# Optimization experiments

Measured on AMD Instinct MI355X. Metric: run time of the kernel, lower is better.

Reference implementation:

```python
"""Hybrid bidirectional encoder trunk (2 layers), applied to two request groups with shared weights.

Per layer (pre-RMSNorm, plain residual adds):
  h = RMSNorm(x)
  z = h @ w_in  -> [pool 512 | ret q 512 | ret k 512 | ret v 1024 | ret swish gate 1024 | branch gates 2*D]
  branch A: multi-scale centred mean pooling (windows 2,4,8,16 over 4 channel groups, cumulative-sum form)
            minus token, per-group linear map, per-channel scale, then projected 512 -> D
  branch B: bidirectional multi-scale retention (4 heads, chunkwise recurrent form, forward + backward scans
            with separate learned decays), per-head group norm, swish gate, then projected 1024 -> D
  merge: sigmoid(gate_A) * A + sigmoid(gate_B) * B, then one output projection D -> D, residual add
  SwiGLU FFN (pre-RMSNorm), residual add
  per-layer input embedding: (p[i] @ w_ple_proj) * sigmoid(RMSNorm(x) @ w_ple_gate), residual add
Final RMSNorm.

Inputs : x_prompt (BATCH, SEQ, D), x_sample (DEC_BATCH, DEC_SEQ, D),
         p_prompt (DEPTH, BATCH, SEQ, 256), p_sample (DEPTH, DEC_BATCH, DEC_SEQ, 256), weights.
Outputs: (y_prompt (BATCH, SEQ, D), y_sample (DEC_BATCH, DEC_SEQ, D)).
"""
import jax, jax.numpy as jnp
from jax import lax

D_MODEL = 1024
BATCH = 1
SEQ = 16384
DEPTH = 2
DEC_BATCH = 2
DEC_SEQ = 16384

PLE_DIM = 256
POOL_GROUPS = 4
POOL_GROUP_DIM = D_MODEL // 8
POOL_WIDTH = POOL_GROUPS * POOL_GROUP_DIM
POOL_WINDOWS = (2, 4, 8, 16)
RET_HEADS = 4
RET_DK = D_MODEL // 8
RET_DV = 2 * RET_DK
RET_QK_WIDTH = RET_HEADS * RET_DK
RET_V_WIDTH = RET_HEADS * RET_DV
N_BRANCHES = 2
CHUNK = 128
D_FF = -(-8 * D_MODEL // (3 * 256)) * 256
IN_WIDTH = POOL_WIDTH + 2 * RET_QK_WIDTH + 2 * RET_V_WIDTH + N_BRANCHES * D_MODEL
IN_SPLITS = (POOL_WIDTH,
             POOL_WIDTH + RET_QK_WIDTH,
             POOL_WIDTH + 2 * RET_QK_WIDTH,
             POOL_WIDTH + 2 * RET_QK_WIDTH + RET_V_WIDTH,
             POOL_WIDTH + 2 * RET_QK_WIDTH + 2 * RET_V_WIDTH)
ROPE_BASE = 10000.0
RMS_EPS = 1e-6
GN_EPS = 1e-5


def rmsnorm(x, g):
    xf = x.astype(jnp.float32)
    y = xf * lax.rsqrt(jnp.mean(xf * xf, axis=-1, keepdims=True) + RMS_EPS)
    return (y * g.astype(jnp.float32)).astype(x.dtype)


def rotary(x, pos):
    half = x.shape[-1] // 2
    inv = 1.0 / (ROPE_BASE ** (jnp.arange(half, dtype=jnp.float32) / half))
    ang = pos.astype(jnp.float32)[:, None] * inv[None, :]
    cos = jnp.cos(ang)[None, :, None, :]
    sin = jnp.sin(ang)[None, :, None, :]
    x1, x2 = x[..., :half], x[..., half:]
    return jnp.concatenate([x1 * cos - x2 * sin, x1 * sin + x2 * cos], axis=-1)


def pool_mixer(xa, pool_w, pool_scale):
    B, L, _ = xa.shape
    xf = xa.astype(jnp.float32)
    cs = jnp.concatenate([jnp.zeros((B, 1, POOL_WIDTH), jnp.float32),
                          lax.cumsum(xf, axis=1)], axis=1)
    t = jnp.arange(L)
    outs = []
    for g, w in enumerate(POOL_WINDOWS):
        sl = slice(g * POOL_GROUP_DIM, (g + 1) * POOL_GROUP_DIM)
        lo = jnp.clip(t - w // 2, 0, L)
        hi = jnp.clip(t + w // 2, 0, L)
        csg = cs[..., sl]
        cnt = (hi - lo).astype(jnp.float32)[None, :, None]
        mean = (jnp.take(csg, hi, axis=1) - jnp.take(csg, lo, axis=1)) / cnt
        outs.append(jnp.einsum('blc,cd->bld', mean - xf[..., sl], pool_w[g].astype(jnp.float32)))
    y = jnp.concatenate(outs, axis=-1) * pool_scale.astype(jnp.float32)
    return y.astype(xa.dtype)


def retention_direction(q, k, v, log_g, inclusive):
    B, L, H, _ = q.shape
    N = L // CHUNK
    idx = jnp.arange(CHUNK, dtype=jnp.float32)
    diff = idx[:, None] - idx[None, :]
    mask = (diff >= 0) if inclusive else (diff > 0)
    dmask = jnp.where(mask[None], jnp.exp(log_g[:, None, None] * jnp.maximum(diff, 0.0)[None]), 0.0)
    q_decay = jnp.exp((idx[:, None] + 1.0) * log_g[None, :])[..., None]
    k_decay = jnp.exp((CHUNK - 1.0 - idx)[:, None] * log_g[None, :])[..., None]
    chunk_decay = jnp.exp(CHUNK * log_g)[None, :, None, None]

    def to_chunks(a):
        return a.reshape(B, N, CHUNK, H, a.shape[-1]).transpose(1, 0, 2, 3, 4)

    def step(S, inp):
        qc, kc, vc = inp
        scores = jnp.einsum('bihd,bjhd->bhij', qc, kc) * dmask[None]
        intra = jnp.einsum('bhij,bjhe->bihe', scores, vc)
        inter = jnp.einsum('bihd,bhde->bihe', qc * q_decay, S)
        S = S * chunk_decay + jnp.einsum('bjhd,bjhe->bhde', kc * k_decay, vc)
        return S, intra + inter

    S0 = jnp.zeros((B, H, q.shape[-1], v.shape[-1]), jnp.float32)
    _, ys = lax.scan(step, S0, (to_chunks(q), to_chunks(k), to_chunks(v)))
    return ys.transpose(1, 0, 2, 3, 4).reshape(B, L, H, v.shape[-1])


def retention_mixer(xq, xk, xv, xg, decay_logit):
    B, L, _ = xq.shape
    pos = jnp.arange(L)
    q = rotary(xq.astype(jnp.float32).reshape(B, L, RET_HEADS, RET_DK), pos)
    k = rotary(xk.astype(jnp.float32).reshape(B, L, RET_HEADS, RET_DK), pos) * (RET_DK ** -0.5)
    v = xv.astype(jnp.float32).reshape(B, L, RET_HEADS, RET_DV)
    log_g = jax.nn.log_sigmoid(decay_logit.astype(jnp.float32))
    fwd = retention_direction(q, k, v, log_g[0], True)
    bwd = jnp.flip(retention_direction(jnp.flip(q, 1), jnp.flip(k, 1), jnp.flip(v, 1), log_g[1], False), 1)
    y = fwd + bwd
    mu = jnp.mean(y, axis=-1, keepdims=True)
    yc = y - mu
    yn = yc * lax.rsqrt(jnp.mean(yc * yc, axis=-1, keepdims=True) + GN_EPS)
    out = yn.reshape(B, L, RET_V_WIDTH) * jax.nn.silu(xg.astype(jnp.float32))
    return out.astype(xq.dtype)


def layer(x, p_i, g_mix, w_in, pool_w, pool_scale, decay_logit, w_pool_out, w_ret_out, w_o,
          g_ffn, w_ffn_in, w_ffn_out, g_ple, w_ple_gate, w_ple_proj):
    B, L, D = x.shape
    h = rmsnorm(x, g_mix)
    z = jnp.einsum('bld,de->ble', h, w_in)
    xa, xq, xk, xv, xg, zgate = jnp.split(z, list(IN_SPLITS), axis=-1)
    a = jnp.einsum('blc,cd->bld', pool_mixer(xa, pool_w, pool_scale), w_pool_out)
    r = jnp.einsum('blc,cd->bld', retention_mixer(xq, xk, xv, xg, decay_logit), w_ret_out)
    gates = jax.nn.sigmoid(zgate.astype(jnp.float32)).reshape(B, L, N_BRANCHES, D).astype(x.dtype)
    merged = gates[:, :, 0, :] * a + gates[:, :, 1, :] * r
    x = x + jnp.einsum('bld,de->ble', merged, w_o)
    h2 = rmsnorm(x, g_ffn)
    gt, up = jnp.split(jnp.einsum('bld,df->blf', h2, w_ffn_in), 2, axis=-1)
    x = x + jnp.einsum('blf,fd->bld', jax.nn.silu(gt) * up, w_ffn_out)
    ple_gate = jax.nn.sigmoid(jnp.einsum('bld,de->ble', rmsnorm(x, g_ple), w_ple_gate).astype(jnp.float32)).astype(x.dtype)
    x = x + jnp.einsum('blp,pd->bld', p_i, w_ple_proj) * ple_gate
    return x


def trunk(x, p, g_mix, w_in, pool_w, pool_scale, decay_logit, w_pool_out, w_ret_out, w_o,
          g_ffn, w_ffn_in, w_ffn_out, g_ple, w_ple_gate, w_ple_proj, g_final):
    for i in range(DEPTH):
        x = layer(x, p[i], g_mix[i], w_in[i], pool_w[i], pool_scale[i], decay_logit[i],
                  w_pool_out[i], w_ret_out[i], w_o[i], g_ffn[i], w_ffn_in[i], w_ffn_out[i],
                  g_ple[i], w_ple_gate[i], w_ple_proj[i])
    return rmsnorm(x, g_final)


def setup_inputs(seed: int = 0) -> dict:
    key = jax.random.key(seed)
    ks = jax.random.split(key, 24)
    f32 = jnp.float32

    def nrm(k, shape, fan_in, scale=1.0):
        return jax.random.normal(k, shape, f32) * (scale * fan_in ** -0.5)

    def gain(k, shape):
        return 1.0 + 0.02 * jax.random.normal(k, shape, f32)

    base_logit = jnp.log(2.0 ** (5.0 + jnp.arange(RET_HEADS, dtype=f32)) - 1.0)
    decay_logit = base_logit[None, None, :] + 0.1 * jax.random.normal(ks[6], (DEPTH, 2, RET_HEADS), f32)
    return {
        "x_prompt": jax.random.normal(ks[0], (BATCH, SEQ, D_MODEL), f32),
        "x_sample": jax.random.normal(ks[1], (DEC_BATCH, DEC_SEQ, D_MODEL), f32),
        "p_prompt": jax.random.normal(ks[2], (DEPTH, BATCH, SEQ, PLE_DIM), f32),
        "p_sample": jax.random.normal(ks[3], (DEPTH, DEC_BATCH, DEC_SEQ, PLE_DIM), f32),
        "g_mix": gain(ks[4], (DEPTH, D_MODEL)),
        "w_in": nrm(ks[5], (DEPTH, D_MODEL, IN_WIDTH), D_MODEL),
        "pool_w": nrm(ks[7], (DEPTH, POOL_GROUPS, POOL_GROUP_DIM, POOL_GROUP_DIM), POOL_GROUP_DIM),
        "pool_scale": gain(ks[8], (DEPTH, POOL_WIDTH)),
        "decay_logit": decay_logit,
        "w_pool_out": nrm(ks[9], (DEPTH, POOL_WIDTH, D_MODEL), POOL_WIDTH),
        "w_ret_out": nrm(ks[10], (DEPTH, RET_V_WIDTH, D_MODEL), RET_V_WIDTH),
        "w_o": nrm(ks[11], (DEPTH, D_MODEL, D_MODEL), D_MODEL, 0.5),
        "g_ffn": gain(ks[12], (DEPTH, D_MODEL)),
        "w_ffn_in": nrm(ks[13], (DEPTH, D_MODEL, 2 * D_FF), D_MODEL),
        "w_ffn_out": nrm(ks[14], (DEPTH, D_FF, D_MODEL), D_FF, 0.5),
        "g_ple": gain(ks[15], (DEPTH, D_MODEL)),
        "w_ple_gate": nrm(ks[16], (DEPTH, D_MODEL, D_MODEL), D_MODEL),
        "w_ple_proj": nrm(ks[17], (DEPTH, PLE_DIM, D_MODEL), PLE_DIM, 0.5),
        "g_final": gain(ks[18], (D_MODEL,)),
    }


def reference(x_prompt, x_sample, p_prompt, p_sample, g_mix, w_in, pool_w, pool_scale, decay_logit,
              w_pool_out, w_ret_out, w_o, g_ffn, w_ffn_in, w_ffn_out, g_ple, w_ple_gate, w_ple_proj,
              g_final):
    y_prompt = trunk(x_prompt, p_prompt, g_mix, w_in, pool_w, pool_scale, decay_logit, w_pool_out,
                     w_ret_out, w_o, g_ffn, w_ffn_in, w_ffn_out, g_ple, w_ple_gate, w_ple_proj, g_final)
    y_sample = trunk(x_sample, p_sample, g_mix, w_in, pool_w, pool_scale, decay_logit, w_pool_out,
                     w_ret_out, w_o, g_ffn, w_ffn_in, w_ffn_out, g_ple, w_ple_gate, w_ple_proj, g_final)
    return (y_prompt, y_sample)
```

## Files before the change

kernel.hip:

```cpp
#include <hip/hip_runtime.h>
#include <hip/hip_cooperative_groups.h>
#include <cstdio>
namespace cg = cooperative_groups;

#ifndef SLOW_TR
#define SLOW_TR 0
#endif
#ifndef REP_MASK
#define REP_MASK 0
#endif
#ifndef MULTI_LAUNCH
#define MULTI_LAUNCH 0
#endif

#define LAS __attribute__((address_space(3)))
typedef unsigned short bf16_t;
typedef short bf16x8 __attribute__((ext_vector_type(8)));
typedef short s16x4 __attribute__((ext_vector_type(4)));
typedef float f32x4 __attribute__((ext_vector_type(4)));
typedef unsigned u32x4 __attribute__((ext_vector_type(4)));
typedef unsigned u32x2 __attribute__((ext_vector_type(2)));

constexpr int SEQ = 16384, DM = 1024, INW = 5632, DFF = 2816, PLE = 256;
constexpr int NPH = 58;
constexpr size_t W_IN = 0, W_PO = W_IN + (size_t)INW * DM * 2, W_RO = W_PO + (size_t)DM * 512 * 2, W_O = W_RO + (size_t)DM * DM * 2,
                 W_FFI = W_O + (size_t)DM * DM * 2, W_FFO = W_FFI + (size_t)INW * DM * 2, W_PG = W_FFO + (size_t)DM * DFF * 2,
                 W_PP = W_PG + (size_t)DM * DM * 2, W_PW = W_PP + (size_t)DM * PLE * 2, W_LAYER = W_PW + (size_t)4 * 128 * 128 * 2;
constexpr size_t WS_W = 0, WS_COS = WS_W + 2 * W_LAYER, WS_SIN = WS_COS + (size_t)SEQ * 64 * 4, WS_XB = WS_SIN + (size_t)SEQ * 64 * 4,
                 WS_SS = WS_XB + 2 * (size_t)SEQ * DM * 2, WS_Z = WS_SS + 2 * (size_t)SEQ * 16 * 4, WS_KV = WS_Z + (size_t)SEQ * INW * 2,
                 WS_PA = WS_KV + (size_t)128 * 4 * 2 * 256 * 128 * 2, WS_RG = WS_PA + (size_t)SEQ * 512 * 2, WS_PB = WS_RG + (size_t)SEQ * DM * 2,
                 WS_END = WS_PB + 2 * (size_t)SEQ * PLE * 2;
constexpr size_t WS_PROJ = WS_END + 16384, WS_END2 = WS_PROJ + (size_t)SEQ * DM * 2;
constexpr int LDS_BYTES = 147456;

typedef float f32x2_t __attribute__((ext_vector_type(2)));
typedef __bf16 bf16x2_t __attribute__((ext_vector_type(2)));
__device__ __forceinline__ unsigned cvt_pk_bf16(float lo, float hi) { const f32x2_t v = {lo, hi}; return __builtin_bit_cast(unsigned, __builtin_convertvector(v, bf16x2_t)); }
__device__ __forceinline__ float bf_lo(unsigned u) { return __uint_as_float(u << 16); }
__device__ __forceinline__ float bf_hi(unsigned u) { return __uint_as_float(u & 0xffff0000u); }
__device__ __forceinline__ float sigmoid_f(float x) { return __builtin_amdgcn_rcpf(1.0f + __expf(-x)); }
__device__ __forceinline__ float sigmoid_sc(float v, float nrl) { return __builtin_amdgcn_rcpf(1.0f + __builtin_amdgcn_exp2f(v * nrl)); }
__device__ __forceinline__ float silu_f(float x) { return x * sigmoid_f(x); }
__device__ __forceinline__ u32x2 pack4(f32x4 v) { u32x2 w; w.x = cvt_pk_bf16(v[0], v[1]); w.y = cvt_pk_bf16(v[2], v[3]); return w; }
__device__ __forceinline__ u32x4 pack8(f32x4 a, f32x4 b) { u32x4 w; w.x = cvt_pk_bf16(a[0], a[1]); w.y = cvt_pk_bf16(a[2], a[3]); w.z = cvt_pk_bf16(b[0], b[1]); w.w = cvt_pk_bf16(b[2], b[3]); return w; }
__device__ __forceinline__ f32x4 unpack_lo4(u32x4 w) { return (f32x4){bf_lo(w.x), bf_hi(w.x), bf_lo(w.y), bf_hi(w.y)}; }
__device__ __forceinline__ f32x4 unpack_hi4(u32x4 w) { return (f32x4){bf_lo(w.z), bf_hi(w.z), bf_lo(w.w), bf_hi(w.w)}; }
__device__ __forceinline__ f32x4 unpack4(u32x2 w) { return (f32x4){bf_lo(w.x), bf_hi(w.x), bf_lo(w.y), bf_hi(w.y)}; }
__device__ __forceinline__ float log2g(const float* logit) {
    const float x = *logit, u = __expf(-x);
    float l = u * (1.f - u * (0.5f - u * (0.33333334f - u * (0.25f - u * (0.2f - u * 0.16666667f)))));
    if (u > 0.0625f) l = __logf(1.0f + u);
    return -l * 1.4426950408889634f;
}
__device__ __forceinline__ float rstd_from_ss(const float* ss) {
    const f32x4* sp = (const f32x4*)ss; const f32x4 a = sp[0], b = sp[1], c = sp[2], d = sp[3];
    const f32x4 t = (a + b) + (c + d); const float s = (t[0] + t[1]) + (t[2] + t[3]);
    return __builtin_amdgcn_rsqf(s * (1.0f / 1024.0f) + 1e-6f);
}

__device__ __forceinline__ float shx(float v, int lane, int m) { return __int_as_float(__builtin_amdgcn_ds_bpermute((lane ^ m) << 2, __float_as_int(v))); }
__device__ __forceinline__ int lane_now() { int l; asm volatile("v_mbcnt_lo_u32_b32 %0, -1, 0\n\tv_mbcnt_hi_u32_b32 %0, -1, %0" : "=v"(l)); return l; }
namespace pg8 {
constexpr int BM = 256, BK = 64, HALF = 128, HTB = HALF * BK * 2, STAGE_BYTES = 8 * HTB, NXCD = 8, WGM = 8;
__host__ __device__ __forceinline__ int lds_byte(int r, int c) { const int st = (r >> 4) * 2 + (c >> 5), rr = r & 15, cc = c & 31, ob = rr * 64 + cc * 2; return st * 1024 + (ob ^ (((ob >> 9) & 1) << 5)); }
__host__ __device__ __forceinline__ void stage_rc(int b, int& R, int& C) { const int st = b / 1024, sb = b % 1024, swz = sb ^ (((sb >> 9) & 1) << 5); R = (st >> 1) * 16 + swz / 64; C = (st & 1) * 32 + (swz % 64) / 2; }
// ... 80 lines not shown
        }
        E(acc, cur, wr, wc, fr, fq);
        if (!has_next) break;
#pragma unroll
        for (int a = 0; a < 2; ++a)
#pragma unroll
            for (int b = 0; b < 2; ++b)
#pragma unroll
                for (int m = 0; m < 4; ++m)
#pragma unroll
                    for (int n = 0; n < 2; ++n) acc[a][b][m][n] = (f32x4){0.f, 0.f, 0.f, 0.f};
        cur = nxt; cA = nA; cB = nB; ++ui;
    }
    PG8_WAIT_V(0);
    if (wr == 0) PG8_BAR;
    PG8_BAR;
#undef PG8_SA
#undef PG8_SB
#undef PG8_STAGE
#undef PG8_LDA
#undef PG8_LDB
#undef PG8_MMA
#undef PG8_WAIT_V
#undef PG8_WAIT_L
#undef PG8_BAR
#undef PG8_SCHED
}
}
using pg8::Unit;

__device__ __forceinline__ void load_rstd8(const float* SS, int row0, int fr, int fq, float (&rstd)[8]) {
    const int ln = fq * 16 + fr;
    f32x4 q[8];
    const float* p0 = SS + (size_t)row0 * 16 + fq * 4;
#pragma unroll
    for (int i = 0; i < 8; ++i) q[i] = *(const f32x4*)(p0 + ((i >> 2) * 128 + (i & 3) * 16) * 16);
#pragma unroll
    for (int i = 0; i < 8; ++i) { float s = (q[i][0] + q[i][1]) + (q[i][2] + q[i][3]); s += shx(s, ln, 16); s += shx(s, ln, 32); rstd[i] = __builtin_amdgcn_rsqf(s * (1.0f / 1024.0f) + 1e-6f); }
}

struct EpiZ {
    static constexpr bool PERM = true;
    bf16_t* Z; const float* SS; const float* COS; const float* SIN;
    __device__ __forceinline__ void operator()(const f32x4 (&acc)[2][2][4][2], const Unit& u, int wr, int wc, int fr, int fq) const {
        { const int l_ = lane_now(); fr = l_ & 15; fq = l_ >> 4; }
        const int row0 = u.pm * 256 + wr * 64 + fr, pn = u.pn, colw = wc * 32 + 8 * fq;
        float rs[8]; load_rstd8(SS, row0, fr, fq, rs);
#pragma unroll
        for (int ai = 0; ai < 2; ++ai)
#pragma unroll
            for (int m = 0; m < 4; ++m) {
                const int row = row0 + ai * 128 + m * 16;
                const float rstd = rs[ai * 4 + m];
                bf16_t* rowp = Z + (size_t)row * INW + pn * 256 + colw;
                if (pn >= 2 && pn < 6) {
                    const int i1 = 16 * wc + 4 * fq;
                    const f32x4 cs = *(const f32x4*)(COS + (size_t)row * 64 + i1), sn = *(const f32x4*)(SIN + (size_t)row * 64 + i1);
                    const float sc = rstd * (pn >= 4 ? 0.08838834764831845f : 1.0f);
#pragma unroll
                    for (int bj = 0; bj < 2; ++bj) {
                        const f32x4 x1 = acc[ai][bj][m][0] * sc, x2 = acc[ai][bj][m][1] * sc;
                        const f32x4 o1 = x1 * cs - x2 * sn, o2 = x1 * sn + x2 * cs;
                        *(u32x4*)(rowp + bj * 128) = pack8(o1, o2);
                    }
                } else {
#pragma unroll
                    for (int bj = 0; bj < 2; ++bj) {
                        f32x4 v0 = acc[ai][bj][m][0], v1 = acc[ai][bj][m][1];
                        const float nrl = rstd * -1.4426950408889634f;
// ... 78 lines not shown
            }
        }
    }
};
template <bool MUL, bool SRC32> struct EpiResid {
    static constexpr bool PERM = true;
    const float* x32; const bf16_t* xb; bf16_t* XBo; float* SSo; const bf16_t* T;
    __device__ __forceinline__ void operator()(const f32x4 (&acc)[2][2][4][2], const Unit& u, int wr, int wc, int fr, int fq) const {
        { const int l_ = lane_now(); fr = l_ & 15; fq = l_ >> 4; }
        const int row0 = u.pm * 256 + wr * 64 + fr, col0 = u.pn * 256 + wc * 32 + 8 * fq;
        constexpr int NB = SRC32 ? 4 : (MUL ? 2 : 1), RG_PER = 8 / NB;
#pragma unroll
        for (int b = 0; b < NB; ++b) {
            f32x4 xr[RG_PER][2][2]; u32x4 xw[RG_PER][2], tw[RG_PER][2];
#pragma unroll
            for (int q = 0; q < RG_PER; ++q)
#pragma unroll
                for (int bj = 0; bj < 2; ++bj) {
                    const int rg = b * RG_PER + q;
                    const size_t off = (size_t)(row0 + (rg >> 2) * 128 + (rg & 3) * 16) * DM + col0 + bj * 128;
                    if (SRC32) { xr[q][bj][0] = *(const f32x4*)(x32 + off); xr[q][bj][1] = *(const f32x4*)(x32 + off + 4); } else xw[q][bj] = *(const u32x4*)(xb + off);
                    if (MUL) tw[q][bj] = *(const u32x4*)(T + off);
                }
#pragma unroll
            for (int q = 0; q < RG_PER; ++q) {
                const int rg = b * RG_PER + q, ai = rg >> 2, m = rg & 3, row = row0 + ai * 128 + m * 16;
                float ss = 0.f;
#pragma unroll
                for (int bj = 0; bj < 2; ++bj) {
                    const size_t off = (size_t)row * DM + col0 + bj * 128;
                    f32x4 v0 = acc[ai][bj][m][0], v1 = acc[ai][bj][m][1];
                    if (MUL) { v0 = v0 * unpack_lo4(tw[q][bj]); v1 = v1 * unpack_hi4(tw[q][bj]); }
                    if (SRC32) { v0 = v0 + xr[q][bj][0]; v1 = v1 + xr[q][bj][1]; } else { v0 = v0 + unpack_lo4(xw[q][bj]); v1 = v1 + unpack_hi4(xw[q][bj]); }
                    *(u32x4*)(XBo + off) = pack8(v0, v1);
                    ss += (v0[0] * v0[0] + v0[1] * v0[1]) + (v0[2] * v0[2] + v0[3] * v0[3]) + (v1[0] * v1[0] + v1[1] * v1[1]) + (v1[2] * v1[2] + v1[3] * v1[3]);
                }
                { const int ln = fq * 16 + fr; ss += shx(ss, ln, 16); ss += shx(ss, ln, 32); }
                if (fq == 0) SSo[(size_t)row * 16 + u.pn * 4 + wc] = ss;
            }
            asm volatile("" ::: "memory");
        }
    }
};

struct EpiStore {
    static constexpr bool PERM = true;
    bf16_t* O;
    __device__ __forceinline__ void operator()(const f32x4 (&acc)[2][2][4][2], const Unit& u, int wr, int wc, int fr, int fq) const {
        { const int l_ = lane_now(); fr = l_ & 15; fq = l_ >> 4; }
        const int row0 = u.pm * 256 + wr * 64 + fr, col0 = u.pn * 256 + wc * 32 + 8 * fq;
#pragma unroll
        for (int ai = 0; ai < 2; ++ai)
#pragma unroll
            for (int m = 0; m < 4; ++m)
#pragma unroll
                for (int bj = 0; bj < 2; ++bj)
                    *(u32x4*)(O + (size_t)(row0 + ai * 128 + m * 16) * DM + col0 + bj * 128) = pack8(acc[ai][bj][m][0], acc[ai][bj][m][1]);
    }
};
struct EpiPle {
    static constexpr bool PERM = true;
    const bf16_t* xb; bf16_t* XBo; float* SSo; const bf16_t* PJ; const float* SS;
    __device__ __forceinline__ void operator()(const f32x4 (&acc)[2][2][4][2], const Unit& u, int wr, int wc, int fr, int fq) const {
        { const int l_ = lane_now(); fr = l_ & 15; fq = l_ >> 4; }
        const int row0 = u.pm * 256 + wr * 64 + fr, col0 = u.pn * 256 + wc * 32 + 8 * fq;
        float rs[8]; load_rstd8(SS, row0, fr, fq, rs);
#pragma unroll
        for (int b = 0; b < 2; ++b) {
            u32x4 xw[4][2], pw[4][2];
#pragma unroll
            for (int q = 0; q < 4; ++q)
#pragma unroll
                for (int bj = 0; bj < 2; ++bj) { const size_t off = (size_t)(row0 + b * 128 + q * 16) * DM + col0 + bj * 128; xw[q][bj] = *(const u32x4*)(xb + off); pw[q][bj] = *(const u32x4*)(PJ + off); }
#pragma unroll
            for (int q = 0; q < 4; ++q) {
                const int row = row0 + b * 128 + q * 16; const float nrl = rs[b * 4 + q] * -1.4426950408889634f;
                float ss = 0.f;
#pragma unroll
                for (int bj = 0; bj < 2; ++bj) {
                    const size_t off = (size_t)row * DM + col0 + bj * 128;
                    f32x4 v0 = acc[b][bj][q][0], v1 = acc[b][bj][q][1];
#pragma unroll
                    for (int j = 0; j < 4; ++j) { v0[j] = sigmoid_sc(v0[j], nrl); v1[j] = sigmoid_sc(v1[j], nrl); }
                    v0 = v0 * unpack_lo4(pw[q][bj]) + unpack_lo4(xw[q][bj]); v1 = v1 * unpack_hi4(pw[q][bj]) + unpack_hi4(xw[q][bj]);
                    *(u32x4*)(XBo + off) = pack8(v0, v1);
                    ss += (v0[0] * v0[0] + v0[1] * v0[1]) + (v0[2] * v0[2] + v0[3] * v0[3]) + (v1[0] * v1[0] + v1[1] * v1[1]) + (v1[2] * v1[2] + v1[3] * v1[3]);
                }
                { const int ln = fq * 16 + fr; ss += shx(ss, ln, 16); ss += shx(ss, ln, 32); }
                if (fq == 0) SSo[(size_t)row * 16 + u.pn * 4 + wc] = ss;
            }
            asm volatile("" ::: "memory");
        }
    }
};

struct Params { const float* in[19]; float* out; unsigned char* ws; int ph_lo, ph_hi; };
typedef const __attribute__((address_space(4))) Params* KPtr;
struct Ctx {
    KPtr P; float* out; unsigned char* ws; int wv, bid, G;
    __device__ __forceinline__ int ftid() const { return wv * 64 + lane_now(); }
    __device__ __forceinline__ bf16_t* W(int layer, size_t off) const { return (bf16_t*)(ws + WS_W + (size_t)layer * W_LAYER + off); }
    __device__ __forceinline__ float* COS() const { return (float*)(ws + WS_COS); }
    __device__ __forceinline__ float* SIN() const { return (float*)(ws + WS_SIN); }
    __device__ __forceinline__ bf16_t* XB(int i) const { return (bf16_t*)(ws + WS_XB + (size_t)i * SEQ * DM * 2); }
    __device__ __forceinline__ float* SS(int i) const { return (float*)(ws + WS_SS + (size_t)i * SEQ * 16 * 4); }
    __device__ __forceinline__ bf16_t* Z() const { return (bf16_t*)(ws + WS_Z); }
    __device__ __forceinline__ bf16_t* KV() const { return (bf16_t*)(ws + WS_KV); }
    __device__ __forceinline__ bf16_t* TMP() const { return (bf16_t*)(ws + WS_KV); }
    __device__ __forceinline__ bf16_t* MG() const { return (bf16_t*)(ws + WS_KV + (size_t)SEQ * DM * 2); }
    __device__ __forceinline__ bf16_t* PA() const { return (bf16_t*)(ws + WS_PA); }
    __device__ __forceinline__ bf16_t* RG() const { return (bf16_t*)(ws + WS_RG); }
    __device__ __forceinline__ bf16_t* PROJ() const { return (bf16_t*)(ws + WS_PROJ); }
    __device__ __forceinline__ bf16_t* PB(int layer) const { return (bf16_t*)(ws + WS_PB + (size_t)layer * SEQ * PLE * 2); }
    __device__ __forceinline__ const float* xin(int s) const { return s == 0 ? P->in[0] : P->in[1] + (size_t)(s - 1) * SEQ * DM; }
    __device__ __forceinline__ const float* pin(int s, int layer) const { return s == 0 ? P->in[2] + (size_t)layer * SEQ * PLE : P->in[3] + (size_t)(layer * 2 + (s - 1)) * SEQ * PLE; }
    __device__ __forceinline__ float* xout(int s) const { return out + (size_t)s * SEQ * DM; }
};

__device__ __forceinline__ int dperm(int c) { return ((c >> 2) & 1) * 64 + 16 * (c >> 5) + 4 * ((c >> 3) & 3) + (c & 3); }
struct MatDesc { const float* W; int ldw, K, N; bf16_t* out; const float* gk; const float* gn; int cm; };
__device__ __forceinline__ MatDesc mat_desc(const Ctx& C, int l, int j) {
    switch (j) {
    case 0: return MatDesc{C.P->in[5] + (size_t)l * DM * INW, INW, DM, INW, C.W(l, W_IN), C.P->in[4] + l * DM, nullptr, 1};
    case 1: return MatDesc{C.P->in[9] + (size_t)l * 512 * DM, DM, 512, DM, C.W(l, W_PO), nullptr, nullptr, 0};
    case 2: return MatDesc{C.P->in[10] + (size_t)l * DM * DM, DM, DM, DM, C.W(l, W_RO), nullptr, nullptr, 0};
    case 3: return MatDesc{C.P->in[11] + (size_t)l * DM * DM, DM, DM, DM, C.W(l, W_O), nullptr, nullptr, 0};
    case 4: return MatDesc{C.P->in[13] + (size_t)l * DM * INW, INW, DM, INW, C.W(l, W_FFI), C.P->in[12] + l * DM, nullptr, 2};
    case 5: return MatDesc{C.P->in[14] + (size_t)l * DFF * DM, DM, DFF, DM, C.W(l, W_FFO), nullptr, nullptr, 0};
    case 6: return MatDesc{C.P->in[16] + (size_t)l * DM * DM, DM, DM, DM, C.W(l, W_PG), C.P->in[15] + l * DM, nullptr, 0};
    case 7: return MatDesc{C.P->in[17] + (size_t)l * PLE * DM, DM, PLE, DM, C.W(l, W_PP), nullptr, nullptr, 0};
    default: { const int g = j - 8; return MatDesc{C.P->in[6] + (size_t)(l * 4 + g) * 128 * 128, 128, 128, 128, C.W(l, W_PW) + g * 128 * 128, nullptr, C.P->in[7] + l * 512 + g * 128, 0}; }
    }
}
__device__ __forceinline__ int mat_items(int j) { return (j == 0 || j == 4) ? (DM / 32) * INW : (j == 1) ? (512 / 32) * DM : (j == 5) ? (DFF / 32) * DM : (j == 7) ? (PLE / 32) * DM : (j >= 8) ? (128 / 32) * 128 : (DM / 32) * DM; }
__device__ void conv_range(const Ctx& C, int l, int jlo, int jhi, int w, int nw) {
    int total = 0;
    for (int j = jlo; j < jhi; ++j) total += mat_items(j);
    for (int it0 = w; it0 < total; it0 += nw) {
        int it = it0, j = jlo;
        for (; j < jhi - 1; ++j) { const int cnt = mat_items(j); if (it < cnt) break; it -= cnt; }
        const MatDesc md = mat_desc(C, l, j);
        const int N = md.N, K = md.K, kb = it / N, n = it - kb * N, k0 = kb * 32;
        int src = n;
        if (md.cm == 1) { if (n >= 512 && n < 1536) { const int sec = (n - 512) >> 7, c = (n - 512) & 127; src = 512 + sec * 128 + dperm(c); } }
        if (md.cm == 2) { const int pn = n >> 8, r = n & 255; src = (r < 128) ? (128 * pn + r) : (DFF + 128 * pn + (r - 128)); }
// ... 40 lines not shown
        if (s_fin >= 0) {
            float* x = C.xout(s_fin) + (size_t)row * DM; const float* gf = C.P->in[18];
            const float rstd = rstd_from_ss(SS0 + (size_t)row * 16);
#pragma unroll
            for (int i = 0; i < 4; ++i) { const int col = lane * 4 + 256 * i; const f32x4 v = unpack4(*(const u32x2*)(XB0 + (size_t)row * DM + col)), g = *(const f32x4*)(gf + col); *(f32x4*)(x + col) = v * rstd * g; }
        }
        if (s_pre >= 0) {
            const float* x = C.xin(s_pre) + (size_t)row * DM; float ss = 0.f;
#pragma unroll
            for (int i = 0; i < 4; ++i) { const int col = lane * 4 + 256 * i; const f32x4 v = *(const f32x4*)(x + col);
                ss += (v[0] * v[0] + v[1] * v[1]) + (v[2] * v[2] + v[3] * v[3]); *(u32x2*)(XB0 + (size_t)row * DM + col) = pack4(v); }
#pragma unroll
            for (int o = 32; o >= 1; o >>= 1) ss += shx(ss, lane, o);
            if (lane < 16) SS0[(size_t)row * 16 + lane] = (lane == 0) ? ss : 0.f;
#pragma unroll
            for (int l = 0; l < 2; ++l) { const f32x4 v = *(const f32x4*)(C.pin(s_pre, l) + (size_t)row * PLE + lane * 4); *(u32x2*)(C.PB(l) + (size_t)row * PLE + lane * 4) = pack4(v); }
        }
    }
}

__device__ __forceinline__ bf16x8 tr_frag(const LAS bf16_t* T, int pitch, int r0, int c0, int fr, int fq) {
#if SLOW_TR
    bf16x8 f;
#pragma unroll
    for (int j = 0; j < 8; ++j) f[j] = (short)T[(r0 + 8 * fq + j) * pitch + c0 + fr];
    return f;
#endif
    const int q = fr >> 2, p = fr & 3;
    const LAS bf16_t* a = T + (r0 + 8 * fq + q) * pitch + c0 + 4 * p;
    const s16x4 lo = __builtin_amdgcn_ds_read_tr16_b64_v4i16((LAS s16x4*)a);
    const s16x4 hi = __builtin_amdgcn_ds_read_tr16_b64_v4i16((LAS s16x4*)(a + 4 * pitch));
    return __builtin_shufflevector(lo, hi, 0, 1, 2, 3, 4, 5, 6, 7);
}
#define MFMA16(a, b, c) __builtin_amdgcn_mfma_f32_16x16x32_bf16((a), (b), (c), 0, 0, 0)

template <int W2> __device__ __forceinline__ void pool_window(const bf16_t* col, int tpos, f32x4& s0, f32x4& s1) {
    u32x4 d[2 * W2];
#pragma unroll
    for (int k = 0; k < 2 * W2; ++k) { const int sp = tpos - W2 + k; const int sc = ((unsigned)sp < (unsigned)SEQ) ? sp : tpos; d[k] = *(const u32x4*)(col + (size_t)sc * INW); }
#pragma unroll
    for (int k = 0; k < 2 * W2; ++k) { const int sp = tpos - W2 + k; const float m = ((unsigned)sp < (unsigned)SEQ) ? 1.0f : 0.0f; s0 = s0 + unpack_lo4(d[k]) * m; s1 = s1 + unpack_hi4(d[k]) * m; }
}
__device__ void phase_a(const Ctx& C, LAS unsigned char* lds, int layer) {
    const int tid = C.ftid(), wid = __builtin_amdgcn_readfirstlane(tid >> 6), lane = tid & 63, fr = lane & 15, fq = lane >> 4;
    LAS bf16_t* Vs = (LAS bf16_t*)lds;
    LAS bf16_t* Kf = Vs + 128 * 264;
    LAS bf16_t* Kb = Kf + 128 * 136;
    const bf16_t* Z = C.Z();
    for (int t = C.bid; t < 1024; t += C.G) {
        __syncthreads();
        if (t < 512) {
            const int c = t >> 2, h = t & 3;
            const float lgf = log2g(C.P->in[8] + layer * 8 + h), lgb = log2g(C.P->in[8] + layer * 8 + 4 + h);
            const bf16_t* zrow = Z + (size_t)(c * 128) * INW;
#pragma unroll
            for (int i = 0; i < 8; ++i) { const int idx = tid + i * 512, r = idx >> 5, v = idx & 31;
                *(LAS u32x4*)(Vs + r * 264 + v * 8) = *(const u32x4*)(zrow + (size_t)r * INW + 1536 + h * 256 + v * 8); }
#pragma unroll
            for (int i = 0; i < 4; ++i) { const int idx = tid + i * 512, r = idx >> 4, v = idx & 15;
                const u32x4 d = *(const u32x4*)(zrow + (size_t)r * INW + 1024 + h * 128 + v * 8);
                const float wf = exp2f(lgf * (float)(127 - r)), wb = exp2f(lgb * (float)r);
                const f32x4 a = unpack_lo4(d), b = unpack_hi4(d);
                *(LAS u32x4*)(Kf + r * 136 + v * 8) = pack8(a * wf, b * wf);
                *(LAS u32x4*)(Kb + r * 136 + v * 8) = pack8(a * wb, b * wb); }
            __syncthreads();
            f32x4 acc[2][8][2];
#pragma unroll
            for (int a = 0; a < 2; ++a)
#pragma unroll
                for (int b = 0; b < 8; ++b) { acc[a][b][0] = (f32x4){0.f, 0.f, 0.f, 0.f}; acc[a][b][1] = (f32x4){0.f, 0.f, 0.f, 0.f}; }
#pragma unroll 1
            for (int kk = 0; kk < 4; ++kk) {
                int fr = lane & 15, fq = lane >> 4; asm volatile("" : "+v"(fr), "+v"(fq));
                bf16x8 vf[2];
#pragma unroll
                for (int et = 0; et < 2; ++et) vf[et] = tr_frag(Vs, 264, 32 * kk, 32 * wid + 16 * et, fr, fq);
#pragma unroll
                for (int dir = 0; dir < 2; ++dir)
#pragma unroll
                    for (int dt = 0; dt < 8; ++dt) {
                        const bf16x8 kf = tr_frag(dir ? Kb : Kf, 136, 32 * kk, 16 * dt, fr, fq);
                        acc[dir][dt][0] = MFMA16(kf, vf[0], acc[dir][dt][0]);
                        acc[dir][dt][1] = MFMA16(kf, vf[1], acc[dir][dt][1]);
                    }
            }
            bf16_t* KV = C.KV();
#pragma unroll
            for (int dir = 0; dir < 2; ++dir)
#pragma unroll
                for (int dt = 0; dt < 8; ++dt)
#pragma unroll
                    for (int et = 0; et < 2; ++et) {
                        const int e = 32 * wid + 16 * et + fr, d = 16 * dt + 4 * fq;
                        *(u32x2*)(KV + ((size_t)(((c * 4 + h) * 2 + dir) * 256 + e)) * 128 + d) = pack4(acc[dir][dt][et]);
                    }
        } else {
            const int pt = t - 512, tb = pt >> 2, g = (pt >= 256) ? 3 - (pt & 3) : (pt & 3), w2 = 1 << g;
            LAS bf16_t* Ds = (LAS bf16_t*)lds;
#pragma unroll 1
            for (int i = 0; i < 4; ++i) {
                const int idx = tid + i * 512, r = idx >> 4, v = idx & 15, tpos = tb * 128 + r;
                const int lo = max(tpos - w2, 0), hi = min(tpos + w2, SEQ);
                const bf16_t* col = Z + g * 128 + v * 8;
                f32x4 s0 = (f32x4){0.f, 0.f, 0.f, 0.f}, s1 = s0;
                if (g == 3) pool_window<8>(col, tpos, s0, s1); else if (g == 2) pool_window<4>(col, tpos, s0, s1); else if (g == 1) pool_window<2>(col, tpos, s0, s1); else pool_window<1>(col, tpos, s0, s1);
                const float inv = 1.0f / (float)(hi - lo);
                const u32x4 d = *(const u32x4*)(col + (size_t)tpos * INW);
                *(LAS u32x4*)(Ds + r * 136 + v * 8) = pack8(s0 * inv - unpack_lo4(d), s1 * inv - unpack_hi4(d));
            }
            __syncthreads();
            const bf16_t* PW = C.W(layer, W_PW) + g * 128 * 128;
            f32x4 acc[8];
#pragma unroll
            for (int dt = 0; dt < 8; ++dt) acc[dt] = (f32x4){0.f, 0.f, 0.f, 0.f};
#pragma unroll 1
            for (int kk = 0; kk < 4; ++kk) {
                const bf16x8 df = *(const LAS bf16x8*)(Ds + (16 * wid + fr) * 136 + 32 * kk + 8 * fq);
#pragma unroll
                for (int dt = 0; dt < 8; ++dt) { const bf16x8 wf = *(const bf16x8*)(PW + (16 * dt + fr) * 128 + 32 * kk + 8 * fq); acc[dt] = MFMA16(wf, df, acc[dt]); }
            }
            bf16_t* PA = C.PA();
            const int row = tb * 128 + 16 * wid + fr;
#pragma unroll
            for (int dt = 0; dt < 8; ++dt) *(u32x2*)(PA + (size_t)row * 512 + g * 128 + 16 * dt + 4 * fq) = pack4(acc[dt]);
        }
    }
}
// ... 125 lines not shown
            const float mean = s * (1.0f / 256.0f), var = fmaxf(q * (1.0f / 256.0f) - mean * mean, 0.f);
            const float rstd = __builtin_amdgcn_rsqf(var + 1e-5f);
            const size_t row = (size_t)(c * 128 + i);
#pragma unroll
            for (int et = 0; et < 2; ++et) {
                const int e = e0 + 16 * et + 4 * fq;
                *(u32x2*)(RG + row * DM + h * 256 + e) = pack4((y[m][et] - mean) * rstd * unpack4(gsw[m][et]));
            }
        }
    }
}

__device__ __forceinline__ void run_phase(const Ctx& C, LAS unsigned char* lds, int ph) {
    if (ph == 0) { phase_p0(C, lds); phase_rows(C, -1, 0); return; }
    const int q = ph - 1, s = q / 19, r = q % 19;
    if (r == 18) { phase_rows(C, s, s < 2 ? s + 1 : -1); return; }
    const int layer = r / 9, st = r % 9, cur = layer, G = C.G, bid = C.bid;
    pg8::StaticOrder S;
    switch (st) {
    case 0: { pg8::Gemm g{C.XB(cur), C.W(layer, W_IN), SEQ, INW, DM}; S.init(SEQ, INW, G, bid, 2);
              EpiZ E{C.Z(), C.SS(cur), C.COS(), C.SIN()}; pg8::gemm_phase(C.ftid(), lds, g, S, E);
              if (s == 0 && G == 256 && bid >= 128) conv_range(C, layer, 4, 8, (bid - 128) * 512 + C.ftid(), 128 * 512); } break;
    case 1: phase_a(C, lds, layer); break;
    case 2: phase_b(C, layer); break;
    case 3: phase_c(C, lds, layer); break;
    case 4: { S.init(SEQ, DM, G, bid);
              { pg8::Gemm g{C.PA(), C.W(layer, W_PO), SEQ, DM, 512}; EpiGen<0> E{C.TMP(), nullptr, C.Z() + 3584, nullptr}; pg8::gemm_phase(C.ftid(), lds, g, S, E); }
              { pg8::Gemm g{C.RG(), C.W(layer, W_RO), SEQ, DM, DM}; EpiGen<1> E{C.MG(), C.TMP(), C.Z() + 3584 + 1024, nullptr}; pg8::gemm_phase(C.ftid(), lds, g, S, E); } } break;
    case 5: { pg8::Gemm g{C.MG(), C.W(layer, W_O), SEQ, DM, DM}; S.init(SEQ, DM, G, bid);
              if (layer == 0) { EpiResid<false, true> E{C.xin(s), nullptr, C.XB(cur ^ 1), C.SS(cur ^ 1), nullptr}; pg8::gemm_phase(C.ftid(), lds, g, S, E); }
              else { EpiResid<false, false> E{nullptr, C.XB(cur), C.XB(cur ^ 1), C.SS(cur ^ 1), nullptr}; pg8::gemm_phase(C.ftid(), lds, g, S, E); } } break;
    case 6: { pg8::Gemm g{C.XB(cur ^ 1), C.W(layer, W_FFI), SEQ, INW, DM}; S.init(SEQ, INW, G, bid);
              EpiSwiGLU E{C.Z(), C.SS(cur ^ 1)}; pg8::gemm_phase(C.ftid(), lds, g, S, E);
              if (s == 0 && layer == 0 && G == 256 && bid >= 128) conv_range(C, 1, 0, 4, (bid - 128) * 512 + C.ftid(), 128 * 512);
              if (G != 256 || bid >= 128) {
                  pg8::StaticOrder S2; if (G == 256) S2.init(SEQ, DM, 128, bid - 128); else S2.init(SEQ, DM, G, bid);
                  pg8::Gemm g2{C.PB(layer), C.W(layer, W_PP), SEQ, DM, PLE}; EpiStore E2{C.PROJ()}; pg8::gemm_phase(C.ftid(), lds, g2, S2, E2); } } break;
    case 7: { pg8::Gemm g{C.Z(), C.W(layer, W_FFO), SEQ, DM, DFF}; S.init(SEQ, DM, G, bid);
              EpiResid<false, false> E{nullptr, C.XB(cur ^ 1), C.XB(cur), C.SS(cur), nullptr}; pg8::gemm_phase(C.ftid(), lds, g, S, E); } break;
    default: { S.init(SEQ, DM, G, bid);
              pg8::Gemm g{C.XB(cur), C.W(layer, W_PG), SEQ, DM, DM}; EpiPle E{C.XB(cur), C.XB(cur ^ 1), C.SS(cur ^ 1), C.PROJ(), C.SS(cur)}; pg8::gemm_phase(C.ftid(), lds, g, S, E); } break;
    }
}


#define XB_TMO      128
#define XB_XCNT(j)  (256  + 64 * (j))
#define XB_XSUB(j)  (1280 + 64 * (j))
#define XB_XGEN(j)  (2304 + 64 * (j))
#define XB_TOP      3328
#define XB_TOPGEN   3392
#define XCD_BAR_WORDS 3456
#define XB_SPIN_CAP (1u << 18)
__device__ __forceinline__ unsigned xb_ld(unsigned* p)              { return __hip_atomic_load(p, __ATOMIC_RELAXED, __HIP_MEMORY_SCOPE_AGENT); }
__device__ __forceinline__ unsigned xb_add(unsigned* p, unsigned v) { return __hip_atomic_fetch_add(p, v, __ATOMIC_RELAXED, __HIP_MEMORY_SCOPE_AGENT); }
__device__ __forceinline__ unsigned xb_xcc_id() { return (unsigned)__builtin_amdgcn_s_getreg((3 << 11) | 20) & 0xFu; }
#define XB_SPIN(cond, bar) do { unsigned _sp = 0; while (cond) { __builtin_amdgcn_s_sleep(1); \
    if ((++_sp & 255u) == 0u) { if (xb_ld(&(bar)[XB_TMO])) break; if (_sp > XB_SPIN_CAP) { atomicAdd(&(bar)[XB_TMO], 1u); break; } } } } while (0)
struct XcdBarrier { unsigned* bar; unsigned x; volatile LAS unsigned* st; };
__device__ __forceinline__ XcdBarrier xcd_barrier_post(unsigned* bar, volatile LAS unsigned* st, bool leader) {
    XcdBarrier b; b.bar = bar; b.x = xb_xcc_id(); b.st = st;
    if (leader) (void)xb_add(&bar[XB_XCNT(b.x)], 1u);
    return b;
}
__device__ __forceinline__ void xcd_barrier_complete(unsigned* bar, unsigned x, unsigned& nloc, unsigned& nx) {
    const unsigned G = gridDim.x * gridDim.y * gridDim.z;
    unsigned sum, cnt, mine, sp = 0u;
    for (;;) {
        sum = 0u; cnt = 0u; mine = 0u;
#pragma unroll
        for (unsigned j = 0; j < 16; ++j) { const unsigned c = xb_ld(&bar[XB_XCNT(j)]); sum += c; cnt += (c > 0u) ? 1u : 0u; mine = (j == x) ? c : mine; }
        if (sum == G) break;
        __builtin_amdgcn_s_sleep(1);
        if ((++sp & 255u) == 0u) { if (xb_ld(&bar[XB_TMO])) break; if (sp > XB_SPIN_CAP) { atomicAdd(&bar[XB_TMO], 1u); break; } }
// ... 29 lines not shown
    __syncthreads();
}

__global__ void __launch_bounds__(512, 2) mk_fwd(Params P) {
    extern __shared__ __attribute__((aligned(16))) unsigned char lds_raw[];
    LAS unsigned char* lds = (LAS unsigned char*)lds_raw;
    const int wv0 = __builtin_amdgcn_readfirstlane((int)threadIdx.x >> 6);
    const bool leader0 = (threadIdx.x == 0);
    volatile LAS unsigned* bst = (volatile LAS unsigned*)(lds + LDS_BYTES - 16);
    XcdBarrier bar; bar.bar = (unsigned*)(P.ws + WS_END); bar.x = 0; bar.st = bst;
    if (P.ph_hi - P.ph_lo > 1) {
        if (leader0) { bst[0] = 0u; bst[1] = 0u; }
        __syncthreads();
        bar = xcd_barrier_post((unsigned*)(P.ws + WS_END), bst, leader0);
    }
    for (int ph = P.ph_lo; ph < P.ph_hi; ++ph) {
        int wv = wv0, bid = blockIdx.x, G = gridDim.x;
        asm volatile("" : "+s"(wv), "+s"(bid), "+s"(G));
        KPtr pp = (KPtr)__builtin_amdgcn_kernarg_segment_ptr();
        asm volatile("" : "+s"(pp));
        Ctx C{pp, pp->out, pp->ws, wv, bid, G};
        run_phase(C, lds, ph);
#if REP_MASK
        { int cls; if (ph == 0) cls = 10; else { const int r = (ph - 1) % 19; cls = (r == 18) ? 9 : (r % 9); }
          if ((REP_MASK >> cls) & 1) { __syncthreads(); run_phase(C, lds, ph); } }
#endif
        if (ph + 1 < P.ph_hi) { if (ph == P.ph_lo) cg::this_grid().sync(); else xcd_barrier(bar, wv0); }
    }
}

extern "C" void kernel_launch(void* const* d_in, const int* in_sizes, int n_in, void* d_out, int out_size, void* d_ws, size_t ws_size, hipStream_t stream) {
    static int grid = 0;
    if (grid == 0) {
        if (n_in != 19 || ws_size < WS_END2) { fprintf(stderr, "kernel_launch: unexpected n_in %d / ws %zu (need %zu)\n", n_in, ws_size, (size_t)WS_END); grid = -1; return; }
        int dev = 0, cus = 0, per_cu = 0;
        hipGetDevice(&dev); hipDeviceGetAttribute(&cus, hipDeviceAttributeMultiprocessorCount, dev);
        hipFuncSetAttribute((const void*)mk_fwd, hipFuncAttributeMaxDynamicSharedMemorySize, LDS_BYTES);
        hipOccupancyMaxActiveBlocksPerMultiprocessor(&per_cu, (const void*)mk_fwd, 512, LDS_BYTES);
        if (per_cu < 1) per_cu = 1;
        (void)hipGetLastError();
        grid = cus * per_cu;
    }
    if (grid < 0) return;
    if (hipMemsetAsync((char*)d_ws + WS_END, 0, XCD_BAR_WORDS * 4, stream) != hipSuccess) { fprintf(stderr, "kernel_launch: memset of barrier words failed\n"); return; }
    Params p{};
    for (int i = 0; i < 19; ++i) p.in[i] = (const float*)d_in[i];
    p.out = (float*)d_out; p.ws = (unsigned char*)d_ws;
#if MULTI_LAUNCH
    for (int ph = 0; ph < NPH; ++ph) { p.ph_lo = ph; p.ph_hi = ph + 1; hipLaunchKernelGGL(mk_fwd, dim3(grid), dim3(512), LDS_BYTES, stream, p); }
#else
    p.ph_lo = 0; p.ph_hi = NPH;
    void* args[] = {&p};
    hipError_t e = hipLaunchCooperativeKernel((const void*)mk_fwd, dim3(grid), dim3(512), args, LDS_BYTES, stream);
    if (e != hipSuccess) fprintf(stderr, "cooperative launch failed: %s (grid %d)\n", hipGetErrorString(e), grid);
#endif
}
```

Before: 5.199 ms.

## Revert PLE projection overlap and retile chunk KV-state MFMA across waves

The PLE projection GEMM no longer runs on idle blocks during the FFN-in phase into a separate buffer. It is back in the final phase as a gate GEMM into TMP followed by a projection GEMM with a multiply-residual epilogue. This drops the extra PROJ workspace and the fused sigmoid epilogue, but serialises two GEMMs in one phase. Separately, the retention chunk K^T V state computation is retiled so each wave owns a 64x64 quadrant of e and d. This reuses each K fragment across four V fragments and writes 8-wide packed stores instead of 4-wide ones.

```diff
diff --git a/kernel.hip b/kernel.hip
--- a/kernel.hip
+++ b/kernel.hip
@@ -30,7 +30,6 @@
                  WS_SS = WS_XB + 2 * (size_t)SEQ * DM * 2, WS_Z = WS_SS + 2 * (size_t)SEQ * 16 * 4, WS_KV = WS_Z + (size_t)SEQ * INW * 2,
                  WS_PA = WS_KV + (size_t)128 * 4 * 2 * 256 * 128 * 2, WS_RG = WS_PA + (size_t)SEQ * 512 * 2, WS_PB = WS_RG + (size_t)SEQ * DM * 2,
                  WS_END = WS_PB + 2 * (size_t)SEQ * PLE * 2;
-constexpr size_t WS_PROJ = WS_END + 16384, WS_END2 = WS_PROJ + (size_t)SEQ * DM * 2;
 constexpr int LDS_BYTES = 147456;
 
 typedef float f32x2_t __attribute__((ext_vector_type(2)));
@@ -177,9 +176,8 @@
 __device__ __forceinline__ void load_rstd8(const float* SS, int row0, int fr, int fq, float (&rstd)[8]) {
     const int ln = fq * 16 + fr;
     f32x4 q[8];
-    const float* p0 = SS + (size_t)row0 * 16 + fq * 4;
-#pragma unroll
-    for (int i = 0; i < 8; ++i) q[i] = *(const f32x4*)(p0 + ((i >> 2) * 128 + (i & 3) * 16) * 16);
+#pragma unroll
+    for (int i = 0; i < 8; ++i) q[i] = *(const f32x4*)(SS + (size_t)(row0 + (i >> 2) * 128 + (i & 3) * 16) * 16 + fq * 4);
 #pragma unroll
     for (int i = 0; i < 8; ++i) { float s = (q[i][0] + q[i][1]) + (q[i][2] + q[i][3]); s += shx(s, ln, 16); s += shx(s, ln, 32); rstd[i] = __builtin_amdgcn_rsqf(s * (1.0f / 1024.0f) + 1e-6f); }
 }
@@ -324,57 +322,6 @@
                     f32x4 v0 = acc[ai][bj][m][0], v1 = acc[ai][bj][m][1];
                     if (MUL) { v0 = v0 * unpack_lo4(tw[q][bj]); v1 = v1 * unpack_hi4(tw[q][bj]); }
                     if (SRC32) { v0 = v0 + xr[q][bj][0]; v1 = v1 + xr[q][bj][1]; } else { v0 = v0 + unpack_lo4(xw[q][bj]); v1 = v1 + unpack_hi4(xw[q][bj]); }
-                    *(u32x4*)(XBo + off) = pack8(v0, v1);
-                    ss += (v0[0] * v0[0] + v0[1] * v0[1]) + (v0[2] * v0[2] + v0[3] * v0[3]) + (v1[0] * v1[0] + v1[1] * v1[1]) + (v1[2] * v1[2] + v1[3] * v1[3]);
-                }
-                { const int ln = fq * 16 + fr; ss += shx(ss, ln, 16); ss += shx(ss, ln, 32); }
-                if (fq == 0) SSo[(size_t)row * 16 + u.pn * 4 + wc] = ss;
-            }
-            asm volatile("" ::: "memory");
-        }
-    }
-};
-
-struct EpiStore {
-    static constexpr bool PERM = true;
-    bf16_t* O;
-    __device__ __forceinline__ void operator()(const f32x4 (&acc)[2][2][4][2], const Unit& u, int wr, int wc, int fr, int fq) const {
-        { const int l_ = lane_now(); fr = l_ & 15; fq = l_ >> 4; }
-        const int row0 = u.pm * 256 + wr * 64 + fr, col0 = u.pn * 256 + wc * 32 + 8 * fq;
-#pragma unroll
-        for (int ai = 0; ai < 2; ++ai)
-#pragma unroll
-            for (int m = 0; m < 4; ++m)
-#pragma unroll
-                for (int bj = 0; bj < 2; ++bj)
-                    *(u32x4*)(O + (size_t)(row0 + ai * 128 + m * 16) * DM + col0 + bj * 128) = pack8(acc[ai][bj][m][0], acc[ai][bj][m][1]);
-    }
-};
-struct EpiPle {
-    static constexpr bool PERM = true;
-    const bf16_t* xb; bf16_t* XBo; float* SSo; const bf16_t* PJ; const float* SS;
-    __device__ __forceinline__ void operator()(const f32x4 (&acc)[2][2][4][2], const Unit& u, int wr, int wc, int fr, int fq) const {
-        { const int l_ = lane_now(); fr = l_ & 15; fq = l_ >> 4; }
-        const int row0 = u.pm * 256 + wr * 64 + fr, col0 = u.pn * 256 + wc * 32 + 8 * fq;
-        float rs[8]; load_rstd8(SS, row0, fr, fq, rs);
-#pragma unroll
-        for (int b = 0; b < 2; ++b) {
-            u32x4 xw[4][2], pw[4][2];
-#pragma unroll
-            for (int q = 0; q < 4; ++q)
-#pragma unroll
-                for (int bj = 0; bj < 2; ++bj) { const size_t off = (size_t)(row0 + b * 128 + q * 16) * DM + col0 + bj * 128; xw[q][bj] = *(const u32x4*)(xb + off); pw[q][bj] = *(const u32x4*)(PJ + off); }
-#pragma unroll
-            for (int q = 0; q < 4; ++q) {
-                const int row = row0 + b * 128 + q * 16; const float nrl = rs[b * 4 + q] * -1.4426950408889634f;
-                float ss = 0.f;
-#pragma unroll
-                for (int bj = 0; bj < 2; ++bj) {
-                    const size_t off = (size_t)row * DM + col0 + bj * 128;
-                    f32x4 v0 = acc[b][bj][q][0], v1 = acc[b][bj][q][1];
-#pragma unroll
-                    for (int j = 0; j < 4; ++j) { v0[j] = sigmoid_sc(v0[j], nrl); v1[j] = sigmoid_sc(v1[j], nrl); }
-                    v0 = v0 * unpack_lo4(pw[q][bj]) + unpack_lo4(xw[q][bj]); v1 = v1 * unpack_hi4(pw[q][bj]) + unpack_hi4(xw[q][bj]);
                     *(u32x4*)(XBo + off) = pack8(v0, v1);
                     ss += (v0[0] * v0[0] + v0[1] * v0[1]) + (v0[2] * v0[2] + v0[3] * v0[3]) + (v1[0] * v1[0] + v1[1] * v1[1]) + (v1[2] * v1[2] + v1[3] * v1[3]);
                 }
@@ -402,7 +349,6 @@
     __device__ __forceinline__ bf16_t* MG() const { return (bf16_t*)(ws + WS_KV + (size_t)SEQ * DM * 2); }
     __device__ __forceinline__ bf16_t* PA() const { return (bf16_t*)(ws + WS_PA); }
     __device__ __forceinline__ bf16_t* RG() const { return (bf16_t*)(ws + WS_RG); }
-    __device__ __forceinline__ bf16_t* PROJ() const { return (bf16_t*)(ws + WS_PROJ); }
     __device__ __forceinline__ bf16_t* PB(int layer) const { return (bf16_t*)(ws + WS_PB + (size_t)layer * SEQ * PLE * 2); }
     __device__ __forceinline__ const float* xin(int s) const { return s == 0 ? P->in[0] : P->in[1] + (size_t)(s - 1) * SEQ * DM; }
     __device__ __forceinline__ const float* pin(int s, int layer) const { return s == 0 ? P->in[2] + (size_t)layer * SEQ * PLE : P->in[3] + (size_t)(layer * 2 + (s - 1)) * SEQ * PLE; }
@@ -509,6 +455,13 @@
     const s16x4 hi = __builtin_amdgcn_ds_read_tr16_b64_v4i16((LAS s16x4*)(a + 4 * pitch));
     return __builtin_shufflevector(lo, hi, 0, 1, 2, 3, 4, 5, 6, 7);
 }
+__device__ __forceinline__ bf16x8 tr_frag_cs(const LAS bf16_t* T, int pitch, int r0, int c0, int fr, int fq) {
+    const int q = fr >> 2, p = fr & 3;
+    const LAS bf16_t* a = T + (r0 + 8 * fq + q) * pitch + c0 + 8 * p;
+    const s16x4 lo = __builtin_amdgcn_ds_read_tr16_b64_v4i16((LAS s16x4*)a);
+    const s16x4 hi = __builtin_amdgcn_ds_read_tr16_b64_v4i16((LAS s16x4*)(a + 4 * pitch));
+    return __builtin_shufflevector(lo, hi, 0, 1, 2, 3, 4, 5, 6, 7);
+}
 #define MFMA16(a, b, c) __builtin_amdgcn_mfma_f32_16x16x32_bf16((a), (b), (c), 0, 0, 0)
 
 template <int W2> __device__ __forceinline__ void pool_window(const bf16_t* col, int tpos, f32x4& s0, f32x4& s1) {
@@ -541,35 +494,38 @@
                 *(LAS u32x4*)(Kf + r * 136 + v * 8) = pack8(a * wf, b * wf);
                 *(LAS u32x4*)(Kb + r * 136 + v * 8) = pack8(a * wb, b * wb); }
             __syncthreads();
-            f32x4 acc[2][8][2];
+            const int eq = wid & 3, dh = wid >> 2;
+            f32x4 acc[2][4][4];
 #pragma unroll
             for (int a = 0; a < 2; ++a)
 #pragma unroll
-                for (int b = 0; b < 8; ++b) { acc[a][b][0] = (f32x4){0.f, 0.f, 0.f, 0.f}; acc[a][b][1] = (f32x4){0.f, 0.f, 0.f, 0.f}; }
+                for (int b = 0; b < 4; ++b)
+#pragma unroll
+                    for (int e4 = 0; e4 < 4; ++e4) acc[a][b][e4] = (f32x4){0.f, 0.f, 0.f, 0.f};
 #pragma unroll 1
             for (int kk = 0; kk < 4; ++kk) {
                 int fr = lane & 15, fq = lane >> 4; asm volatile("" : "+v"(fr), "+v"(fq));
-                bf16x8 vf[2];
-#pragma unroll
-                for (int et = 0; et < 2; ++et) vf[et] = tr_frag(Vs, 264, 32 * kk, 32 * wid + 16 * et, fr, fq);
+                bf16x8 vf[4];
+#pragma unroll
+                for (int et = 0; et < 4; ++et) vf[et] = tr_frag(Vs, 264, 32 * kk, 64 * eq + 16 * et, fr, fq);
 #pragma unroll
                 for (int dir = 0; dir < 2; ++dir)
 #pragma unroll
-                    for (int dt = 0; dt < 8; ++dt) {
-                        const bf16x8 kf = tr_frag(dir ? Kb : Kf, 136, 32 * kk, 16 * dt, fr, fq);
-                        acc[dir][dt][0] = MFMA16(kf, vf[0], acc[dir][dt][0]);
-                        acc[dir][dt][1] = MFMA16(kf, vf[1], acc[dir][dt][1]);
+                    for (int dt = 0; dt < 4; ++dt) {
+                        const bf16x8 kf = tr_frag_cs(dir ? Kb : Kf, 136, 32 * kk, 64 * dh + 32 * (dt >> 1) + 4 * (dt & 1), fr, fq);
+#pragma unroll
+                        for (int et = 0; et < 4; ++et) acc[dir][dt][et] = MFMA16(kf, vf[et], acc[dir][dt][et]);
                     }
             }
             bf16_t* KV = C.KV();
 #pragma unroll
             for (int dir = 0; dir < 2; ++dir)
 #pragma unroll
-                for (int dt = 0; dt < 8; ++dt)
-#pragma unroll
-                    for (int et = 0; et < 2; ++et) {
-                        const int e = 32 * wid + 16 * et + fr, d = 16 * dt + 4 * fq;
-                        *(u32x2*)(KV + ((size_t)(((c * 4 + h) * 2 + dir) * 256 + e)) * 128 + d) = pack4(acc[dir][dt][et]);
+                for (int j = 0; j < 2; ++j)
+#pragma unroll
+                    for (int et = 0; et < 4; ++et) {
+                        const int e = 64 * eq + 16 * et + fr, d = 64 * dh + 32 * j + 8 * fq;
+                        *(u32x4*)(KV + ((size_t)(((c * 4 + h) * 2 + dir) * 256 + e)) * 128 + d) = pack8(acc[dir][2 * j][et], acc[dir][2 * j + 1][et]);
                     }
         } else {
             const int pt = t - 512, tb = pt >> 2, g = (pt >= 256) ? 3 - (pt & 3) : (pt & 3), w2 = 1 << g;
@@ -761,14 +717,12 @@
               else { EpiResid<false, false> E{nullptr, C.XB(cur), C.XB(cur ^ 1), C.SS(cur ^ 1), nullptr}; pg8::gemm_phase(C.ftid(), lds, g, S, E); } } break;
     case 6: { pg8::Gemm g{C.XB(cur ^ 1), C.W(layer, W_FFI), SEQ, INW, DM}; S.init(SEQ, INW, G, bid);
               EpiSwiGLU E{C.Z(), C.SS(cur ^ 1)}; pg8::gemm_phase(C.ftid(), lds, g, S, E);
-              if (s == 0 && layer == 0 && G == 256 && bid >= 128) conv_range(C, 1, 0, 4, (bid - 128) * 512 + C.ftid(), 128 * 512);
-              if (G != 256 || bid >= 128) {
-                  pg8::StaticOrder S2; if (G == 256) S2.init(SEQ, DM, 128, bid - 128); else S2.init(SEQ, DM, G, bid);
-                  pg8::Gemm g2{C.PB(layer), C.W(layer, W_PP), SEQ, DM, PLE}; EpiStore E2{C.PROJ()}; pg8::gemm_phase(C.ftid(), lds, g2, S2, E2); } } break;
+              if (s == 0 && layer == 0 && G == 256 && bid >= 128) conv_range(C, 1, 0, 4, (bid - 128) * 512 + C.ftid(), 128 * 512); } break;
     case 7: { pg8::Gemm g{C.Z(), C.W(layer, W_FFO), SEQ, DM, DFF}; S.init(SEQ, DM, G, bid);
               EpiResid<false, false> E{nullptr, C.XB(cur ^ 1), C.XB(cur), C.SS(cur), nullptr}; pg8::gemm_phase(C.ftid(), lds, g, S, E); } break;
     default: { S.init(SEQ, DM, G, bid);
-              pg8::Gemm g{C.XB(cur), C.W(layer, W_PG), SEQ, DM, DM}; EpiPle E{C.XB(cur), C.XB(cur ^ 1), C.SS(cur ^ 1), C.PROJ(), C.SS(cur)}; pg8::gemm_phase(C.ftid(), lds, g, S, E); } break;
+              { pg8::Gemm g{C.XB(cur), C.W(layer, W_PG), SEQ, DM, DM}; EpiGen<2> E{C.TMP(), nullptr, nullptr, C.SS(cur)}; pg8::gemm_phase(C.ftid(), lds, g, S, E); }
+              { pg8::Gemm g{C.PB(layer), C.W(layer, W_PP), SEQ, DM, PLE}; EpiResid<true, false> E{nullptr, C.XB(cur), C.XB(cur ^ 1), C.SS(cur ^ 1), C.TMP()}; pg8::gemm_phase(C.ftid(), lds, g, S, E); } } break;
     }
 }
 
@@ -864,7 +818,7 @@
 extern "C" void kernel_launch(void* const* d_in, const int* in_sizes, int n_in, void* d_out, int out_size, void* d_ws, size_t ws_size, hipStream_t stream) {
     static int grid = 0;
     if (grid == 0) {
-        if (n_in != 19 || ws_size < WS_END2) { fprintf(stderr, "kernel_launch: unexpected n_in %d / ws %zu (need %zu)\n", n_in, ws_size, (size_t)WS_END); grid = -1; return; }
+        if (n_in != 19 || ws_size < WS_END + XCD_BAR_WORDS * 4) { fprintf(stderr, "kernel_launch: unexpected n_in %d / ws %zu (need %zu)\n", n_in, ws_size, (size_t)WS_END); grid = -1; return; }
         int dev = 0, cus = 0, per_cu = 0;
         hipGetDevice(&dev); hipDeviceGetAttribute(&cus, hipDeviceAttributeMultiprocessorCount, dev);
         hipFuncSetAttribute((const void*)mk_fwd, hipFuncAttributeMaxDynamicSharedMemorySize, LDS_BYTES);
```

New measurement: 5.194 ms. About the same (-0.1%).
